# Performance work log

Measured on AMD Instinct MI355X. Metric: run time of the kernel, lower is better.

Reference implementation:

```python
"""One layer of a chunk-causal hybrid streaming-encoder trunk (Hymba-style parallel head groups).

Inputs:
  x   (BATCH, SEQ, D_MODEL)      residual stream
  mem (BATCH, MEM_LEN, D_MODEL)  fixed memory tokens for cross-attention
  plus per-layer parameters stacked along a leading DEPTH axis.
Output: (BATCH, SEQ, D_MODEL).

Per layer (sandwich RMSNorm around every sub-layer):
  1. token mixing: ONE combined input projection whose columns are partitioned into
     head group A (sliding-window GQA with learned attention sinks, chunk-banded, NoPE)
     and head group B (HGRN2 gated linear recurrence with state expansion, chunkwise form);
     group outputs concatenated, ONE output projection.
  2. cross-attention (4 heads) into the memory tokens.
  3. dense SwiGLU FFN.
"""
import jax, jax.numpy as jnp
from jax import lax
import numpy as np

D_MODEL = 1024
BATCH = 8
SEQ = 4096
DEPTH = 1

CHUNK = 64
D_MIX = D_MODEL
SWA_HEAD_DIM = 64
SWA_HEADS = (D_MIX // 2) // SWA_HEAD_DIM
SWA_KV_HEADS = 2
SWA_WIDTH = SWA_HEADS * SWA_HEAD_DIM
SWA_KV_WIDTH = SWA_KV_HEADS * SWA_HEAD_DIM
WINDOW = 128
WINDOW_CHUNKS = WINDOW // CHUNK
HGRN_HEAD_DIM = 128
HGRN_WIDTH = D_MIX - SWA_WIDTH
HGRN_HEADS = HGRN_WIDTH // HGRN_HEAD_DIM
IN_SIZES = (SWA_WIDTH, SWA_KV_WIDTH, SWA_KV_WIDTH,
            HGRN_WIDTH, HGRN_WIDTH, HGRN_WIDTH, HGRN_WIDTH)
D_IN = sum(IN_SIZES)
IN_SPLITS = [int(v) for v in np.cumsum(IN_SIZES)[:-1]]
MEM_LEN = 256
XATTN_HEADS = 4
XATTN_HEAD_DIM = D_MODEL // XATTN_HEADS
D_FF = ((8 * D_MODEL // 3 + 255) // 256) * 256
RMS_EPS = 1e-6
NEG_INF = -1e30


def rms_norm(x, g):
    xf = x.astype(jnp.float32)
    y = xf * lax.rsqrt(jnp.mean(xf * xf, axis=-1, keepdims=True) + RMS_EPS)
    return (y * g.astype(jnp.float32)).astype(x.dtype)


def swa_with_sinks(q, k, v, sinks):
    """Chunk-banded sliding-window GQA with per-head sink logits (NoPE).
    q (B,T,Hq,Dh), k/v (B,T,Hkv,Dh), sinks (Hq,). A frame in chunk c reads every frame of
    chunks c-WINDOW_CHUNKS .. c. Returns (B,T,Hq*Dh)."""
    B, T, Hq, Dh = q.shape
    Hkv = k.shape[2]
    G = Hq // Hkv
    NC = T // CHUNK
    WC = WINDOW_CHUNKS
    L = (WC + 1) * CHUNK
    qc = q.reshape(B, NC, CHUNK, Hkv, G, Dh)
    pad = ((0, 0), (WC * CHUNK, 0), (0, 0), (0, 0))
    kc = jnp.pad(k, pad).reshape(B, NC + WC, CHUNK, Hkv, Dh)
    vc = jnp.pad(v, pad).reshape(B, NC + WC, CHUNK, Hkv, Dh)
    kband = jnp.concatenate([kc[:, j:j + NC] for j in range(WC + 1)], axis=2)
    vband = jnp.concatenate([vc[:, j:j + NC] for j in range(WC + 1)], axis=2)
    band_chunk = jnp.arange(NC)[:, None] - WC + jnp.arange(WC + 1)[None, :]
    valid = jnp.repeat(band_chunk >= 0, CHUNK, axis=1)
    s = jnp.einsum('bnqhgd,bnkhd->bnhgqk', qc, kband).astype(jnp.float32) * (Dh ** -0.5)
    s = jnp.where(valid[None, :, None, None, None, :], s, NEG_INF)
    sink = jnp.broadcast_to(sinks.astype(jnp.float32).reshape(1, 1, Hkv, G, 1, 1),
                            (B, NC, Hkv, G, CHUNK, 1))
    p = jax.nn.softmax(jnp.concatenate([s, sink], axis=-1), axis=-1)[..., :L]
    o = jnp.einsum('bnhgqk,bnkhd->bnqhgd', p.astype(v.dtype), vband)
    return o.reshape(B, T, Hq * Dh)


def hgrn2(q, f_logit, i, g, lb, onorm_g):
    """HGRN2 recurrence in chunkwise form.
    q, f_logit (B,T,H,Dk); i, g (B,T,H,Dv); lb (H,Dk) lower bound; onorm_g (Dv,).
    f = lb + (1-lb) sigmoid(f_logit), k = 1-f,
    S_t = diag(f_t) S_{t-1} + k_t i_t^T,  o_t = S_t^T q_t,
    output = RMSNorm(o) * silu(g). Returns (B,T,H*Dv)."""
    B, T, H, Dk = q.shape
    Dv = i.shape[-1]
    NC = T // CHUNK
    f32 = jnp.float32
    qf = jax.nn.silu(q.astype(f32)) * (Dk ** -0.5)
    lbf = lb.astype(f32)
    f = lbf + (1.0 - lbf) * jax.nn.sigmoid(f_logit.astype(f32))
    kf = 1.0 - f
    logf = jnp.log(f)

    def chunks(a):
        return a.reshape(B, NC, CHUNK, H, a.shape[-1]).transpose(0, 3, 1, 2, 4)

    qc, kc, vc, lc = chunks(qf), chunks(kf), chunks(i.astype(f32)), chunks(logf)
    b = jnp.cumsum(lc, axis=3)
    b_mid = b[:, :, :, CHUNK // 2 - 1:CHUNK // 2]
    b_last = b[:, :, :, CHUNK - 1:CHUNK]
    A = jnp.einsum('bhnqd,bhnkd->bhnqk', qc * jnp.exp(b - b_mid), kc * jnp.exp(b_mid - b))
    causal = jnp.tril(jnp.ones((CHUNK, CHUNK), dtype=bool))
    A = jnp.where(causal, A, 0.0)
    o_intra = jnp.einsum('bhnqk,bhnkv->bhnqv', A, vc)
    kv = jnp.einsum('bhnkd,bhnkv->bhndv', kc * jnp.exp(b_last - b), vc)
    decay = jnp.exp(b_last[:, :, :, 0, :])

    def step(S, inp):
        d, u = inp
        return d[..., None] * S + u, S

    S0 = jnp.zeros((B, H, Dk, Dv), f32)
    _, S_prev = lax.scan(step, S0, (jnp.moveaxis(decay, 2, 0), jnp.moveaxis(kv, 2, 0)))
    S_prev = jnp.moveaxis(S_prev, 0, 2)
    o_inter = jnp.einsum('bhnqd,bhndv->bhnqv', qc * jnp.exp(b), S_prev)
    o = (o_intra + o_inter).transpose(0, 2, 3, 1, 4).reshape(B, T, H, Dv)
    o = rms_norm(o, onorm_g) * jax.nn.silu(g.astype(f32))
    return o.reshape(B, T, H * Dv).astype(q.dtype)


def cross_attention(u, m, wq, wk, wv, wo):
    """u (B,T,D) queries, m (B,M,D) normalised memory; 4-head NoPE attention."""
    B, T, _ = u.shape
    M = m.shape[1]
    q = (u @ wq).reshape(B, T, XATTN_HEADS, XATTN_HEAD_DIM)
    k = (m @ wk).reshape(B, M, XATTN_HEADS, XATTN_HEAD_DIM)
    v = (m @ wv).reshape(B, M, XATTN_HEADS, XATTN_HEAD_DIM)
    s = jnp.einsum('bthd,bmhd->bhtm', q, k).astype(jnp.float32) * (XATTN_HEAD_DIM ** -0.5)
    p = jax.nn.softmax(s, axis=-1).astype(v.dtype)
    o = jnp.einsum('bhtm,bmhd->bthd', p, v).reshape(B, T, D_MODEL)
    return o @ wo


def setup_inputs(seed: int = 0) -> dict:
    key = jax.random.key(seed)
    ks = jax.random.split(key, 24)
    f32 = jnp.float32

    def nrm(k, shape, scale):
        return jax.random.normal(k, shape, f32) * scale

    def gain(k, shape):
        return 1.0 + 0.05 * jax.random.normal(k, shape, f32)

    return {
        "x": nrm(ks[0], (BATCH, SEQ, D_MODEL), 1.0),
        "mem": nrm(ks[1], (BATCH, MEM_LEN, D_MODEL), 1.0),
        "w_in": nrm(ks[2], (DEPTH, D_MODEL, D_IN), D_MODEL ** -0.5),
        "sinks": nrm(ks[3], (DEPTH, SWA_HEADS), 0.5),
        "hgrn_lb": nrm(ks[4], (DEPTH + 1, HGRN_WIDTH), 0.1),
        "hgrn_onorm": gain(ks[5], (DEPTH, HGRN_HEAD_DIM)),
        "w_out": nrm(ks[6], (DEPTH, D_MIX, D_MODEL), D_MIX ** -0.5),
        "g_mix_pre": gain(ks[7], (DEPTH, D_MODEL)),
        "g_mix_post": gain(ks[8], (DEPTH, D_MODEL)),
        "g_mem": gain(ks[9], (DEPTH, D_MODEL)),
        "g_x_pre": gain(ks[10], (DEPTH, D_MODEL)),
        "g_x_post": gain(ks[11], (DEPTH, D_MODEL)),
        "wq_x": nrm(ks[12], (DEPTH, D_MODEL, D_MODEL), D_MODEL ** -0.5),
        "wk_x": nrm(ks[13], (DEPTH, D_MODEL, D_MODEL), D_MODEL ** -0.5),
        "wv_x": nrm(ks[14], (DEPTH, D_MODEL, D_MODEL), D_MODEL ** -0.5),
        "wo_x": nrm(ks[15], (DEPTH, D_MODEL, D_MODEL), D_MODEL ** -0.5),
        "g_ffn_pre": gain(ks[16], (DEPTH, D_MODEL)),
        "g_ffn_post": gain(ks[17], (DEPTH, D_MODEL)),
        "w_gate": nrm(ks[18], (DEPTH, D_MODEL, D_FF), D_MODEL ** -0.5),
        "w_up": nrm(ks[19], (DEPTH, D_MODEL, D_FF), D_MODEL ** -0.5),
        "w_down": nrm(ks[20], (DEPTH, D_FF, D_MODEL), D_FF ** -0.5),
    }


def reference(x, mem, w_in, sinks, hgrn_lb, hgrn_onorm, w_out, g_mix_pre, g_mix_post,
              g_mem, g_x_pre, g_x_post, wq_x, wk_x, wv_x, wo_x, g_ffn_pre, g_ffn_post,
              w_gate, w_up, w_down):
    B, T, _ = x.shape
    lb_all = jnp.cumsum(jax.nn.softmax(hgrn_lb.astype(jnp.float32), axis=0), axis=0)
    h = x
    for l in range(DEPTH):
        u = rms_norm(h, g_mix_pre[l])
        z = u @ w_in[l]
        qa, ka, va, qh, fh, ih, gh = jnp.split(z, IN_SPLITS, axis=-1)
        ya = swa_with_sinks(qa.reshape(B, T, SWA_HEADS, SWA_HEAD_DIM),
                            ka.reshape(B, T, SWA_KV_HEADS, SWA_HEAD_DIM),
                            va.reshape(B, T, SWA_KV_HEADS, SWA_HEAD_DIM),
                            sinks[l])
        hv = HGRN_WIDTH // HGRN_HEADS
        yh = hgrn2(qh.reshape(B, T, HGRN_HEADS, HGRN_HEAD_DIM),
                   fh.reshape(B, T, HGRN_HEADS, HGRN_HEAD_DIM),
                   ih.reshape(B, T, HGRN_HEADS, hv),
                   gh.reshape(B, T, HGRN_HEADS, hv),
                   lb_all[l].reshape(HGRN_HEADS, HGRN_HEAD_DIM),
                   hgrn_onorm[l])
        y = jnp.concatenate([ya, yh.astype(ya.dtype)], axis=-1) @ w_out[l]
        h = h + rms_norm(y, g_mix_post[l])
        u = rms_norm(h, g_x_pre[l])
        m = rms_norm(mem, g_mem[l])
        y = cross_attention(u, m, wq_x[l], wk_x[l], wv_x[l], wo_x[l])
        h = h + rms_norm(y, g_x_post[l])
        u = rms_norm(h, g_ffn_pre[l])
        y = (jax.nn.silu(u @ w_gate[l]) * (u @ w_up[l])) @ w_down[l]
        h = h + rms_norm(y, g_ffn_post[l])
    return h
```

## Files before the change

kernel.hip:

```cpp
#include <hip/hip_runtime.h>
#include <hip/hip_cooperative_groups.h>
#include <cstdio>
#include <cstdint>
namespace cg = cooperative_groups;

#define LAS __attribute__((address_space(3)))
#define GAS __attribute__((address_space(1)))
typedef unsigned short bf16_t;
typedef short bf16x8 __attribute__((ext_vector_type(8)));
typedef short s16x4 __attribute__((ext_vector_type(4)));
typedef float f32x2 __attribute__((ext_vector_type(2)));
typedef float f32x4 __attribute__((ext_vector_type(4)));
typedef float f32x16 __attribute__((ext_vector_type(16)));
typedef unsigned u32x2 __attribute__((ext_vector_type(2)));
typedef unsigned u32x4 __attribute__((ext_vector_type(4)));
typedef __bf16 bf16x2_t __attribute__((ext_vector_type(2)));

#ifndef MK_PER_PHASE
#define MK_PER_PHASE 0
#endif

constexpr int BATCH = 8, T = 4096, D = 1024, M = BATCH * T;
constexpr int DIN = 2816, DFF = 2816, MEM = 256, MROWS = BATCH * MEM;
constexpr int ZQA = 0, ZKA = 512, ZVA = 640, ZQB = 768, ZFB = 1280, ZIB = 1792, ZGB = 2304;
constexpr float RMS_EPS = 1e-6f;
constexpr int NWAVES = 8, NTHREADS = 512;

constexpr size_t MiB = 1u << 20;
constexpr size_t WS_WIN = 2 * MiB;
constexpr size_t WS_WOUT = 8 * MiB;
constexpr size_t WS_WQB = 10 * MiB;
constexpr size_t WS_WKV = 12 * MiB;
constexpr size_t WS_WOT = 16 * MiB;
constexpr size_t WS_WGU = 18 * MiB;
constexpr size_t WS_WD = 30 * MiB;
constexpr size_t WS_MN = 36 * MiB;
constexpr size_t WS_KV = 40 * MiB;
constexpr size_t WS_MC = 48 * MiB;
constexpr size_t WS_VW = 64 * MiB;
constexpr size_t WS_U = 96 * MiB;
constexpr size_t WS_P = 160 * MiB;
constexpr size_t WS_Z = 224 * MiB;
constexpr size_t WS_END = 400 * MiB;
constexpr size_t WS_Y12 = WS_Z;
constexpr size_t WS_Y3 = WS_U;

constexpr int RING_BYTES = 131072;
constexpr int XS_OFF = RING_BYTES;
constexpr int LDS_BYTES = 147456;

__device__ __forceinline__ unsigned pk2(float lo, float hi) { f32x2 v = {lo, hi}; bf16x2_t b = __builtin_convertvector(v, bf16x2_t); return __builtin_bit_cast(unsigned, b); }
__device__ __forceinline__ float bf_lo(unsigned u) { return __uint_as_float(u << 16); }
__device__ __forceinline__ float bf_hi(unsigned u) { return __uint_as_float(u & 0xffff0000u); }
__device__ __forceinline__ float wave_sum(float v) {
#pragma unroll
    for (int o = 1; o < 64; o <<= 1) v += __shfl_xor(v, o);
    return v;
}
__device__ __forceinline__ float fast_exp2(float x) { return __builtin_amdgcn_exp2f(x); }
__device__ __forceinline__ float fast_rcp(float x) { return __builtin_amdgcn_rcpf(x); }
__device__ __forceinline__ float sigmoidf_(float x) { return fast_rcp(1.0f + fast_exp2(-1.4426950408889634f * x)); }
#define LDS_WAIT() asm volatile("s_waitcnt lgkmcnt(0)" ::: "memory")
#define MFMA32(a, b, c) __builtin_amdgcn_mfma_f32_32x32x16_bf16((a), (b), (c), 0, 0, 0)

namespace pg8 {
constexpr int BM = 256, BK = 64, HALF = 128, HTB = HALF * BK * 2, NXCD = 8, WGM = 8;
__host__ __device__ __forceinline__ int lds_byte(int r, int c) { const int st = (r >> 4) * 2 + (c >> 5), rr = r & 15, cc = c & 31, ob = rr * 64 + cc * 2; return st * 1024 + (ob ^ (((ob >> 9) & 1) << 5)); }
__host__ __device__ __forceinline__ void stage_rc(int b, int& R, int& C) { const int st = b / 1024, sb = b % 1024, swz = sb ^ (((sb >> 9) & 1) << 5); R = (st >> 1) * 16 + swz / 64; C = (st & 1) * 32 + (swz % 64) / 2; }
__host__ __device__ __forceinline__ int perm32(int rho) { const int n = rho >> 4, i = rho & 15; return 8 * (i >> 2) + 4 * n + (i & 3); }

struct Unit { int pm, pn, kind; };

__device__ __forceinline__ void tile_of(int L, int nM, int nN, int& pm, int& pn) {
    const int nwg = nM * nN; int wgid = L;
    { const int q = nwg / NXCD, r = nwg % NXCD, xcd = wgid % NXCD, off = wgid / NXCD; wgid = (xcd < r ? xcd * (q + 1) : r * (q + 1) + (xcd - r) * q) + off; }
    const int nig = WGM * nN, gid = wgid / nig, fm = gid * WGM, gsz = (nM - fm) < WGM ? (nM - fm) : WGM;
    pm = fm + ((wgid % nig) % gsz); pn = (wgid % nig) / gsz;
}
struct OrderMN {
    int nM, nN, G, c;
    __device__ __forceinline__ bool next(int i, Unit& u) const { const int L = i * G + c; if (c < 0 || L >= nM * nN) return false; tile_of(L, nM, nN, u.pm, u.pn); u.kind = 0; return true; }
};
struct OrderG1 {
    int G, c;
    __device__ __forceinline__ bool next(int i, Unit& u) const {
        const int L = i * G + c;
        if (L < 128 * 11) { tile_of(L, 128, 11, u.pm, u.pn); u.kind = 0; return true; }
        const int L2 = L - 128 * 11; if (L2 >= 64) return false;
        u.pm = L2 >> 3; u.pn = L2 & 7; u.kind = 1; return true;
    }
};
struct OrderLin {
    int nM, nN, G, c;
    __device__ __forceinline__ bool next(int i, Unit& u) const { const int L = i * G + c; if (c < 0 || L >= nM * nN) return false; u.pm = L / nN; u.pn = L % nN; u.kind = 0; return true; }
};

struct ProbPlain { const bf16_t* A; const bf16_t* Bt; int K, lda, ldb;
    __device__ __forceinline__ const char* a_ptr(const Unit& u) const { return (const char*)(A + (size_t)u.pm * 256 * lda); }
    __device__ __forceinline__ const char* b_ptr(const Unit& u) const { return (const char*)(Bt + (size_t)u.pn * 256 * ldb); } };
struct ProbG1 { const bf16_t* A0; const bf16_t* B0; const bf16_t* A1; const bf16_t* B1; int K, lda, ldb;
    __device__ __forceinline__ const char* a_ptr(const Unit& u) const { return (const char*)((u.kind ? A1 : A0) + (size_t)u.pm * 256 * lda); }
    __device__ __forceinline__ const char* b_ptr(const Unit& u) const { return (const char*)((u.kind ? B1 : B0) + (size_t)u.pn * 256 * ldb); } };
struct ProbBatchB { const bf16_t* A; const bf16_t* Bt; int K, lda, ldb;
    __device__ __forceinline__ const char* a_ptr(const Unit& u) const { return (const char*)(A + (size_t)u.pm * 256 * lda); }
    __device__ __forceinline__ const char* b_ptr(const Unit& u) const { return (const char*)(Bt + (size_t)(u.pm >> 4) * 1024 * 1024 + (size_t)u.pn * 256 * ldb); } };
struct ProbMcat { const bf16_t* KV; const bf16_t* WqB; int K, lda, ldb;
    __device__ __forceinline__ const char* a_ptr(const Unit& u) const { return (const char*)(KV + (size_t)(u.pm >> 2) * 256 * 2048 + (u.pm & 3) * 256); }
    __device__ __forceinline__ const char* b_ptr(const Unit& u) const { return (const char*)(WqB + (size_t)u.pn * 256 * 1024 + (u.pm & 3) * 256); } };
struct ProbVW { const bf16_t* WoT; const bf16_t* KV; int K, lda, ldb;
    __device__ __forceinline__ const char* a_ptr(const Unit& u) const { return (const char*)(WoT + (size_t)(u.pm & 3) * 256 * 1024 + u.pn * 256); }
    __device__ __forceinline__ const char* b_ptr(const Unit& u) const { return (const char*)(KV + (size_t)(u.pm >> 2) * 256 * 2048 + 1024 + u.pn * 256); } };

struct EpiBf16 {
    static constexpr bool PERM = true, NEEDS_BAR = false;
    bf16_t* O0; int ldc0; bf16_t* O1; int ldc1;
    __device__ __forceinline__ void operator()(f32x4 (&acc)[2][2][4][2], const Unit& u, int wr, int wc, int fr, int fq, LAS unsigned char*) const {
        bf16_t* O = u.kind ? O1 : O0; const int ldc = u.kind ? ldc1 : ldc0;
        const int row0 = u.pm * BM + wr * 64 + fr, col0 = u.pn * BM + wc * 32 + 8 * fq;
#pragma unroll
        for (int ai = 0; ai < 2; ++ai)
#pragma unroll
            for (int m = 0; m < 4; ++m) { bf16_t* rowp = O + (size_t)(row0 + ai * HALF + m * 16) * ldc + col0;
#pragma unroll
                for (int bj = 0; bj < 2; ++bj) { const f32x4 v0 = acc[ai][bj][m][0], v1 = acc[ai][bj][m][1];
                    u32x4 w; w.x = pk2(v0[0], v0[1]); w.y = pk2(v0[2], v0[3]); w.z = pk2(v1[0], v1[1]); w.w = pk2(v1[2], v1[3]);
                    *(u32x4*)(rowp + bj * HALF) = w; } }
// ... 213 lines not shown
            u32x2* o8 = (u32x2*)(uout + (size_t)m * D) + lane;
#pragma unroll
            for (int j = 0; j < 4; ++j) { u32x2 w; w.x = pk2(hv[j].x * r2 * gq[j].x, hv[j].y * r2 * gq[j].y); w.y = pk2(hv[j].z * r2 * gq[j].z, hv[j].w * r2 * gq[j].w); o8[64 * j] = w; }
        }
    }
}

__device__ __forceinline__ void swa_item(LAS unsigned char* lds, const bf16_t* Z, bf16_t* YM, const float* sinks, int item, int tid) {
    const int kvh = item & 1, n = (item >> 1) & 63, b = item >> 7;
    const int wave = tid >> 6, lane = tid & 63, r = lane & 31, h = lane >> 5;
    constexpr int KST = 144, VST = 392;
    LAS unsigned char* Ks = lds;
    LAS unsigned char* Vt = lds + 192 * KST;
    const long tok0 = (long)b * T + (long)(n - 2) * 64;
    for (int id = tid; id < 1536; id += NTHREADS) {
        const int key = id >> 3, c = id & 7; const int ch = n - 2 + (key >> 6);
        u32x4 kq = {0u, 0u, 0u, 0u}, vq = {0u, 0u, 0u, 0u};
        if (ch >= 0) { const bf16_t* row = Z + (size_t)(tok0 + key) * DIN; kq = *(const u32x4*)(row + ZKA + kvh * 64 + c * 8); vq = *(const u32x4*)(row + ZVA + kvh * 64 + c * 8); }
        *(LAS u32x4*)(Ks + key * KST + c * 16) = kq;
#pragma unroll
        for (int i = 0; i < 8; ++i) { const unsigned w = vq[i >> 1]; *(LAS unsigned short*)(Vt + (c * 8 + i) * VST + key * 2) = (unsigned short)((i & 1) ? (w >> 16) : (w & 0xffffu)); }
    }
    const int hq = kvh * 4 + (wave >> 1);
    const size_t tq = (size_t)b * T + n * 64 + (wave & 1) * 32 + r;
    bf16x8 qf[4];
#pragma unroll
    for (int s = 0; s < 4; ++s) qf[s] = *(const bf16x8*)(Z + tq * DIN + ZQA + hq * 64 + 16 * s + 8 * h);
    const float sink = sinks[hq];
    __syncthreads();
    f32x16 st[6];
#pragma unroll
    for (int kt = 0; kt < 6; ++kt) {
#pragma unroll
        for (int i = 0; i < 16; ++i) st[kt][i] = 0.f;
#pragma unroll
        for (int s = 0; s < 4; ++s) { const bf16x8 a = *(const LAS bf16x8*)(Ks + (kt * 32 + r) * KST + (16 * s + 8 * h) * 2); st[kt] = MFMA32(a, qf[s], st[kt]); }
    }
    const bool v0 = n >= 2, v1 = n >= 1;
    float mx = sink;
#pragma unroll
    for (int kt = 0; kt < 6; ++kt) { const bool valid = kt < 2 ? v0 : (kt < 4 ? v1 : true);
        if (valid) {
#pragma unroll
            for (int i = 0; i < 16; ++i) { st[kt][i] *= 0.125f; mx = fmaxf(mx, st[kt][i]); } } }
    mx = fmaxf(mx, __shfl_xor(mx, 32));
    float sum = 0.f;
#pragma unroll
    for (int kt = 0; kt < 6; ++kt) { const bool valid = kt < 2 ? v0 : (kt < 4 ? v1 : true);
#pragma unroll
        for (int i = 0; i < 16; ++i) { const float p = valid ? fast_exp2((st[kt][i] - mx) * 1.4426950408889634f) : 0.f; st[kt][i] = p; sum += p; } }
    sum += __shfl_xor(sum, 32);
    sum += fast_exp2((sink - mx) * 1.4426950408889634f);
    const float inv = 1.0f / sum;
    f32x16 o[2];
#pragma unroll
    for (int dt = 0; dt < 2; ++dt)
#pragma unroll
        for (int i = 0; i < 16; ++i) o[dt][i] = 0.f;
#pragma unroll
    for (int kt = 0; kt < 6; ++kt)
#pragma unroll
        for (int s = 0; s < 2; ++s) {
            u32x4 pw; pw.x = pk2(st[kt][8 * s + 0], st[kt][8 * s + 1]); pw.y = pk2(st[kt][8 * s + 2], st[kt][8 * s + 3]); pw.z = pk2(st[kt][8 * s + 4], st[kt][8 * s + 5]); pw.w = pk2(st[kt][8 * s + 6], st[kt][8 * s + 7]);
            const bf16x8 pb = __builtin_bit_cast(bf16x8, pw);
#pragma unroll
            for (int dt = 0; dt < 2; ++dt) {
                const LAS unsigned char* vp = Vt + (dt * 32 + r) * VST + (kt * 32 + 16 * s + 4 * h) * 2;
                u32x4 aw; const u32x2 a0 = *(const LAS u32x2*)vp, a1 = *(const LAS u32x2*)(vp + 16); aw.x = a0.x; aw.y = a0.y; aw.z = a1.x; aw.w = a1.y;
                o[dt] = MFMA32(__builtin_bit_cast(bf16x8, aw), pb, o[dt]);
            }
        }
    bf16_t* orow = YM + tq * D + hq * 64;
#pragma unroll
    for (int dt = 0; dt < 2; ++dt)
#pragma unroll
        for (int g = 0; g < 4; ++g) { u32x2 w; w.x = pk2(o[dt][4 * g] * inv, o[dt][4 * g + 1] * inv); w.y = pk2(o[dt][4 * g + 2] * inv, o[dt][4 * g + 3] * inv);
            *(u32x2*)(orow + 32 * dt + 8 * g + 4 * h) = w; }
    __syncthreads();
}

constexpr int HG_QD = 0, HG_KD = 17408, HG_QB = 34816, HG_KLT = 52224, HG_IT = 70656, HG_AM = 89088, HG_OB1 = 98304, HG_PART = 132096, HG_DEC = 136192;
constexpr int HG_OB0 = 0;
constexpr int RS = 272, TS = 144, OS = 528;
static_assert(HG_DEC + 512 <= LDS_BYTES, "hgrn lds");
__device__ __forceinline__ void hgrn_seq(LAS unsigned char* lds, const bf16_t* Z, bf16_t* YM, const float* lbp, const float* onorm, int bh, int tid) {
    const int b = bh >> 2, hh = bh & 3;
    const int wave = tid >> 6, lane = tid & 63, r = lane & 31, h = lane >> 5;
    const int cp = tid & 63, rg = tid >> 6;
    float lbv[2];
#pragma unroll
    for (int e = 0; e < 2; ++e) { const float a0 = lbp[hh * 128 + 2 * cp + e], a1 = lbp[512 + hh * 128 + 2 * cp + e]; lbv[e] = 1.0f / (1.0f + __expf(a1 - a0)); }
    const int vt = wave & 3, dh = wave >> 2;
    f32x16 S[2];
#pragma unroll
    for (int i = 0; i < 16; ++i) { S[0][i] = 0.f; S[1][i] = 0.f; }
    const int nt_ = tid >> 3, nseg = tid & 7;
    f32x4 og[4];
#pragma unroll
    for (int j = 0; j < 4; ++j) og[j] = *(const f32x4*)(onorm + nseg * 16 + 4 * j);
    LAS float* PART = (LAS float*)(lds + HG_PART);
    LAS float* DEC = (LAS float*)(lds + HG_DEC);
    for (int c = 0; c < 64; ++c) {
        const size_t tokc = (size_t)b * T + (size_t)c * 64;
        unsigned qv[8], fv[8], iv[8];
#pragma unroll
        for (int i = 0; i < 8; ++i) { const bf16_t* row = Z + (tokc + rg * 8 + i) * DIN + hh * 128 + 2 * cp;
            qv[i] = *(const unsigned*)(row + ZQB); fv[i] = *(const unsigned*)(row + ZFB); iv[i] = *(const unsigned*)(row + ZIB); }
        float cs[2][8], kk[2][8];
#pragma unroll
        for (int e = 0; e < 2; ++e) { float run = 0.f;
#pragma unroll
            for (int i = 0; i < 8; ++i) { const float fl = e ? bf_hi(fv[i]) : bf_lo(fv[i]); const float f = lbv[e] + (1.0f - lbv[e]) * sigmoidf_(fl);
                run += __builtin_amdgcn_logf(f); cs[e][i] = run; kk[e][i] = 1.0f - f; }
            PART[rg * 128 + 2 * cp + e] = run; }
        __syncthreads();
        {
            u32x4 itw[2];
#pragma unroll
            for (int e = 0; e < 2; ++e) {
                itw[e].x = e ? ((iv[0] >> 16) | (iv[1] & 0xffff0000u)) : ((iv[0] & 0xffffu) | (iv[1] << 16));
                itw[e].y = e ? ((iv[2] >> 16) | (iv[3] & 0xffff0000u)) : ((iv[2] & 0xffffu) | (iv[3] << 16));
                itw[e].z = e ? ((iv[4] >> 16) | (iv[5] & 0xffff0000u)) : ((iv[4] & 0xffffu) | (iv[5] << 16));
                itw[e].w = e ? ((iv[6] >> 16) | (iv[7] & 0xffff0000u)) : ((iv[6] & 0xffffu) | (iv[7] << 16));
                *(LAS u32x4*)(lds + HG_IT + (2 * cp + e) * TS + rg * 16) = itw[e];
            }
            float qd[2][8], qb[2][8], kd[2][8], kl[2][8];
#pragma unroll
            for (int e = 0; e < 2; ++e) { const int d = 2 * cp + e;
                float offs = 0.f, bmid = 0.f, blast = 0.f;
#pragma unroll
                for (int q = 0; q < 8; ++q) { const float p = PART[q * 128 + d]; offs += (q < rg) ? p : 0.f; bmid += (q < 4) ? p : 0.f; blast += p; }
                const float cM = fast_exp2(bmid), cL = fast_exp2(blast - bmid);
                if (rg == 0) DEC[d] = fast_exp2(blast);
#pragma unroll
                for (int i = 0; i < 8; ++i) { const float bb = offs + cs[e][i]; const float e1 = fast_exp2(bb - bmid), e2 = fast_exp2(bmid - bb);
                    const float q = e ? bf_hi(qv[i]) : bf_lo(qv[i]); const float sq = q * sigmoidf_(q) * 0.08838834764831845f;
                    qd[e][i] = sq * e1; qb[e][i] = qd[e][i] * cM; kd[e][i] = kk[e][i] * e2; kl[e][i] = kd[e][i] * cL; }
                u32x4 w; w.x = pk2(kl[e][0], kl[e][1]); w.y = pk2(kl[e][2], kl[e][3]); w.z = pk2(kl[e][4], kl[e][5]); w.w = pk2(kl[e][6], kl[e][7]);
                *(LAS u32x4*)(lds + HG_KLT + d * TS + rg * 16) = w;
            }
#pragma unroll
            for (int i = 0; i < 8; ++i) { const int t = rg * 8 + i;
                *(LAS unsigned*)(lds + HG_QD + t * RS + cp * 4) = pk2(qd[0][i], qd[1][i]);
                *(LAS unsigned*)(lds + HG_QB + t * RS + cp * 4) = pk2(qb[0][i], qb[1][i]);
                *(LAS unsigned*)(lds + HG_KD + t * RS + cp * 4) = pk2(kd[0][i], kd[1][i]); }
        }
        __syncthreads();
        if (wave < 4) {
            const int tt = (wave == 0) ? 0 : 1, ttp = (wave == 2) ? 1 : 0;
            f32x16 a;
#pragma unroll
            for (int i = 0; i < 16; ++i) a[i] = 0.f;
            const int tq_ = (wave == 3) ? 0 : tt, tp_ = (wave == 3) ? 1 : ttp;
            if (wave < 3) {
#pragma unroll
                for (int s = 0; s < 8; ++s) {
                    const bf16x8 ka = *(const LAS bf16x8*)(lds + HG_KD + (32 * tp_ + r) * RS + (16 * s + 8 * h) * 2);
                    const bf16x8 qb_ = *(const LAS bf16x8*)(lds + HG_QD + (32 * tq_ + r) * RS + (16 * s + 8 * h) * 2);
                    a = MFMA32(ka, qb_, a);
                }
            }
            const int t = 32 * tq_ + r;
#pragma unroll
            for (int g = 0; g < 4; ++g) { float x[4];
#pragma unroll
                for (int j = 0; j < 4; ++j) { const int tp = 32 * tp_ + 8 * g + 4 * h + j; x[j] = (tp <= t) ? a[4 * g + j] : 0.f; }
                u32x2 w; w.x = pk2(x[0], x[1]); w.y = pk2(x[2], x[3]);
                *(LAS u32x2*)(lds + HG_AM + t * TS + (32 * tp_ + 8 * g + 4 * h) * 2) = w; }
        }
        __syncthreads();
        {
            f32x16 o[2];
#pragma unroll
            for (int tt = 0; tt < 2; ++tt) {
#pragma unroll
                for (int i = 0; i < 16; ++i) o[tt][i] = 0.f;
#pragma unroll
                for (int s = 0; s < 2; ++s) {
                    const bf16x8 aa = *(const LAS bf16x8*)(lds + HG_AM + (32 * tt + r) * TS + (32 * dh + 16 * s + 8 * h) * 2);
                    const bf16x8 ib = *(const LAS bf16x8*)(lds + HG_IT + (32 * vt + r) * TS + (32 * dh + 16 * s + 8 * h) * 2);
                    o[tt] = MFMA32(aa, ib, o[tt]);
                }
            }
#pragma unroll
            for (int dt = 0; dt < 2; ++dt)
#pragma unroll
                for (int s = 0; s < 2; ++s) {
                    u32x4 sw; sw.x = pk2(S[dt][8 * s + 0], S[dt][8 * s + 1]); sw.y = pk2(S[dt][8 * s + 2], S[dt][8 * s + 3]); sw.z = pk2(S[dt][8 * s + 4], S[dt][8 * s + 5]); sw.w = pk2(S[dt][8 * s + 6], S[dt][8 * s + 7]);
                    const bf16x8 sb = __builtin_bit_cast(bf16x8, sw);
#pragma unroll
                    for (int tt = 0; tt < 2; ++tt) {
                        const LAS unsigned char* qp = lds + HG_QB + (32 * tt + r) * RS + (64 * dh + 32 * dt + 16 * s + 4 * h) * 2;
                        u32x4 aw; const u32x2 a0 = *(const LAS u32x2*)qp, a1 = *(const LAS u32x2*)(qp + 16); aw.x = a0.x; aw.y = a0.y; aw.z = a1.x; aw.w = a1.y;
                        o[tt] = MFMA32(__builtin_bit_cast(bf16x8, aw), sb, o[tt]);
                    }
                }
#pragma unroll
            for (int dt = 0; dt < 2; ++dt) {
#pragma unroll
                for (int i = 0; i < 16; ++i) S[dt][i] *= DEC[64 * dh + 32 * dt + (i & 3) + 8 * (i >> 2) + 4 * h];
#pragma unroll
                for (int s = 0; s < 4; ++s) {
                    const bf16x8 ka = *(const LAS bf16x8*)(lds + HG_KLT + (64 * dh + 32 * dt + r) * TS + (16 * s + 8 * h) * 2);
                    const bf16x8 ib = *(const LAS bf16x8*)(lds + HG_IT + (32 * vt + r) * TS + (16 * s + 8 * h) * 2);
                    S[dt] = MFMA32(ka, ib, S[dt]);
                }
            }
            LAS unsigned char* ob = lds + (dh ? HG_OB1 : HG_OB0);
#pragma unroll
            for (int tt = 0; tt < 2; ++tt)
#pragma unroll
                for (int i = 0; i < 16; ++i) *(LAS float*)(ob + (32 * tt + (i & 3) + 8 * (i >> 2) + 4 * h) * OS + (32 * vt + r) * 4) = o[tt][i];
        }
        __syncthreads();
        {
            f32x4 ov[4]; float ss = 0.f;
#pragma unroll
            for (int j = 0; j < 4; ++j) { const f32x4 a = *(const LAS f32x4*)(lds + HG_OB0 + nt_ * OS + (nseg * 16 + 4 * j) * 4), bq = *(const LAS f32x4*)(lds + HG_OB1 + nt_ * OS + (nseg * 16 + 4 * j) * 4);
                ov[j] = a + bq; ss += (ov[j].x * ov[j].x + ov[j].y * ov[j].y) + (ov[j].z * ov[j].z + ov[j].w * ov[j].w); }
            ss += __shfl_xor(ss, 1); ss += __shfl_xor(ss, 2); ss += __shfl_xor(ss, 4);
            const float rstd = 1.0f / sqrtf(ss * (1.f / 128.f) + RMS_EPS);
            const bf16_t* grow = Z + (tokc + nt_) * DIN + ZGB + hh * 128 + nseg * 16;
            const u32x4 g0 = *(const u32x4*)grow, g1 = *(const u32x4*)(grow + 8);
            float gf[16];
#pragma unroll
            for (int j = 0; j < 4; ++j) { gf[2 * j] = bf_lo(g0[j]); gf[2 * j + 1] = bf_hi(g0[j]); gf[8 + 2 * j] = bf_lo(g1[j]); gf[8 + 2 * j + 1] = bf_hi(g1[j]); }
            float y[16];
#pragma unroll
            for (int j = 0; j < 4; ++j)
#pragma unroll
                for (int q = 0; q < 4; ++q) { const float g = gf[4 * j + q]; y[4 * j + q] = ov[j][q] * rstd * og[j][q] * (g * sigmoidf_(g)); }
            u32x4 w0, w1;
            w0.x = pk2(y[0], y[1]); w0.y = pk2(y[2], y[3]); w0.z = pk2(y[4], y[5]); w0.w = pk2(y[6], y[7]);
            w1.x = pk2(y[8], y[9]); w1.y = pk2(y[10], y[11]); w1.z = pk2(y[12], y[13]); w1.w = pk2(y[14], y[15]);
            bf16_t* orow = YM + (tokc + nt_) * D + 512 + hh * 128 + nseg * 16;
            *(u32x4*)orow = w0; *(u32x4*)(orow + 8) = w1;
        }
    }
    __syncthreads();
}

constexpr int NPH = 11;
__global__ void __launch_bounds__(NTHREADS, 2) fwd_kernel(Args args) {
    extern __shared__ __attribute__((aligned(16))) unsigned char lds_raw[];
    LAS unsigned char* lds = (LAS unsigned char*)lds_raw;
    LAS unsigned char* xs = lds + XS_OFF;
    const int tid = threadIdx.x, lane = tid & 63, wave = __builtin_amdgcn_readfirstlane(tid >> 6);
    const int G = gridDim.x, bx = blockIdx.x;
    const int gw = bx * NWAVES + wave, NGW = G * NWAVES;
    unsigned char* ws = args.ws;
    bf16_t* WinT = (bf16_t*)(ws + WS_WIN); bf16_t* WoutT = (bf16_t*)(ws + WS_WOUT); bf16_t* WqB = (bf16_t*)(ws + WS_WQB); bf16_t* WkvT = (bf16_t*)(ws + WS_WKV);
    bf16_t* WoT = (bf16_t*)(ws + WS_WOT); bf16_t* WguT = (bf16_t*)(ws + WS_WGU); bf16_t* WdT = (bf16_t*)(ws + WS_WD);
    bf16_t* MN = (bf16_t*)(ws + WS_MN); bf16_t* KV = (bf16_t*)(ws + WS_KV); bf16_t* MC = (bf16_t*)(ws + WS_MC); bf16_t* VW = (bf16_t*)(ws + WS_VW);
    bf16_t* U = (bf16_t*)(ws + WS_U); bf16_t* P = (bf16_t*)(ws + WS_P); bf16_t* Z = (bf16_t*)(ws + WS_Z);
    float* Y12 = (float*)(ws + WS_Y12); float* Y3 = (float*)(ws + WS_Y3);
    const int lo = args.ph_lo, hi = args.ph_hi;
    cg::grid_group grid = cg::this_grid();
#ifndef PH_MASK
#define PH_MASK 0xfff
#endif
#define IN(k) (((PH_MASK >> (k)) & 1) && lo <= (k) && (k) < hi)
#define SEAM(k) do { if (IN(k) && IN((k) + 1)) grid.sync(); } while (0)

    if (IN(0)) {
        LAS float* scr = (LAS float*)(lds + wave * 16384);
        constexpr int I_IN = 16 * 88, I_SQ = 16 * 32, I_FF = 16 * 88, I_DN = 44 * 32;
        constexpr int NIT = I_IN + 4 * I_SQ + 2 * I_FF + I_DN;
        for (int it = gw; it < NIT; it += NGW) {
            int q = it;
            if (q < I_IN) { const int kb = q / 88, nb = q % 88; transpose_item(args.in[I_WIN], DIN, WinT, D, 64 * kb, 32 * nb, 32 * nb, 1.f, scr, lane); continue; } q -= I_IN;
            if (q < I_SQ) { const int kb = q / 32, nb = q % 32; transpose_item(args.in[I_WOUT], D, WoutT, D, 64 * kb, 32 * nb, 32 * nb, 1.f, scr, lane); continue; } q -= I_SQ;
            if (q < I_SQ) { const int kb = q / 32, nb = q % 32; transpose_item(args.in[I_WK], D, WkvT, D, 64 * kb, 32 * nb, 32 * nb, 1.f, scr, lane); continue; } q -= I_SQ;
            if (q < I_SQ) { const int kb = q / 32, nb = q % 32; transpose_item(args.in[I_WV], D, WkvT, D, 64 * kb, 32 * nb, 1024 + 32 * nb, 1.f, scr, lane); continue; } q -= I_SQ;
            if (q < I_SQ) { const int kb = q / 32, nb = q % 32; transpose_item(args.in[I_WO], D, WoT, D, 64 * kb, 32 * nb, 32 * nb, 1.f, scr, lane); continue; } q -= I_SQ;
            if (q < I_FF) { const int kb = q / 88, nb = q % 88, n0 = 32 * nb; transpose_item(args.in[I_WGATE], DFF, WguT, D, 64 * kb, n0, 256 * (n0 >> 7) + (n0 & 127), 1.f, scr, lane); continue; } q -= I_FF;
            if (q < I_FF) { const int kb = q / 88, nb = q % 88, n0 = 32 * nb; transpose_item(args.in[I_WUP], DFF, WguT, D, 64 * kb, n0, 256 * (n0 >> 7) + 128 + (n0 & 127), 1.f, scr, lane); continue; } q -= I_FF;
            { const int kb = q / 32, nb = q % 32; transpose_item(args.in[I_WDOWN], D, WdT, DFF, 64 * kb, 32 * nb, 32 * nb, 1.f, scr, lane); }
        }
        for (int i = gw * 64 + lane; i < D * D / 4; i += NGW * 64) { const f32x4 v = ((const f32x4*)args.in[I_WQ])[i]; u32x2 w; w.x = pk2(v.x * 0.0625f, v.y * 0.0625f); w.y = pk2(v.z * 0.0625f, v.w * 0.0625f); ((u32x2*)WqB)[i] = w; }
        for (int m = gw; m < MROWS; m += NGW) rms_row_to_bf16(args.in[I_MEM] + (size_t)m * D, args.in[I_GMEM], MN + (size_t)m * D, lane);
        for (int m = gw; m < M; m += NGW) rms_row_to_bf16(args.in[I_X] + (size_t)m * D, args.in[I_GMIXPRE], U + (size_t)m * D, lane);
    }
    SEAM(0);
    if (IN(1)) {
        pg8::ProbG1 g{U, WinT, MN, WkvT, D, D, D}; pg8::OrderG1 S{G, bx}; pg8::EpiBf16 E{Z, DIN, KV, 2048};
        pg8::gemm_phase(lds, xs, g, S, E);
    }
    SEAM(1);
    if (IN(2)) {
        if (bx < 32 && G > 64) { hgrn_seq(lds, Z, P, args.in[I_LB], args.in[I_ONORM], bx, tid); }
        else {
            const int nsw = (G > 64) ? G - 32 : G, c = (G > 64) ? bx - 32 : bx;
            if (G <= 64) { for (int bh = bx; bh < 32; bh += G) hgrn_seq(lds, Z, P, args.in[I_LB], args.in[I_ONORM], bh, tid); }
            for (int it = c; it < 1024; it += nsw) swa_item(lds, Z, P, args.in[I_SINKS], it, tid);
        }
    }
    SEAM(2);
    if (IN(3)) {
#ifndef NO_MC
        { pg8::ProbMcat g{KV, WqB, args.k_small, 2048, 1024}; pg8::OrderLin S{32, 4, G, bx}; pg8::EpiBf16 E{MC, 1024, MC, 1024}; pg8::gemm_phase(lds, xs, g, S, E); }
#endif
#ifndef NO_VW
        { pg8::ProbVW g{WoT, KV, args.k_small, 1024, 2048}; pg8::OrderLin S{32, 4, G, (bx + G / 2) % G}; pg8::EpiBf16 E{VW, 1024, VW, 1024}; pg8::gemm_phase(lds, xs, g, S, E); }
#endif
#ifndef NO_G2
        pg8::ProbPlain g{P, WoutT, D, D, D}; pg8::OrderMN S{128, 4, G, bx}; pg8::EpiF32 E{Y12, D};
        pg8::gemm_phase(lds, xs, g, S, E);
#endif
    }
    SEAM(3);
    if (IN(4)) rownorm_pass(Y12, args.in[I_X], args.out, args.in[I_GMIXPOST], args.in[I_GXPRE], U, gw, NGW, lane);
    SEAM(4);
    if (IN(5)) {
        pg8::ProbBatchB g{U, MC, D, D, D}; pg8::OrderMN S{128, 4, G, bx}; pg8::EpiSoftmax E{P, D};
        pg8::gemm_phase(lds, xs, g, S, E);
    }
    SEAM(5);
    if (IN(6)) {
        pg8::ProbBatchB g{P, VW, D, D, D}; pg8::OrderMN S{128, 4, G, bx}; pg8::EpiF32 E{Y12, D};
        pg8::gemm_phase(lds, xs, g, S, E);
    }
    SEAM(6);
    if (IN(7)) rownorm_pass(Y12, args.out, args.out, args.in[I_GXPOST], args.in[I_GFFNPRE], U, gw, NGW, lane);
    SEAM(7);
    if (IN(8)) {
        pg8::ProbPlain g{U, WguT, D, D, D}; pg8::OrderMN S{128, 22, G, bx}; pg8::EpiSwiGLU E{Z, DFF};
        pg8::gemm_phase(lds, xs, g, S, E);
    }
    SEAM(8);
    if (IN(9)) {
        pg8::ProbPlain g{Z, WdT, DFF, DFF, DFF}; pg8::OrderMN S{128, 4, G, bx}; pg8::EpiF32 E{Y3, D};
        pg8::gemm_phase(lds, xs, g, S, E);
    }
    SEAM(9);
    if (IN(10)) rownorm_pass(Y3, args.out, args.out, args.in[I_GFFNPOST], nullptr, nullptr, gw, NGW, lane);
#undef IN
#undef SEAM
}

extern "C" void kernel_launch(void* const* d_in, const int* in_sizes, int n_in, void* d_out, int out_size, void* d_ws, size_t ws_size, hipStream_t stream) {
    static int grid = 0;
    if (grid == 0) {
        if (n_in != 21 || out_size != M * D || ws_size < WS_END) { fprintf(stderr, "kernel_launch: unexpected problem (n_in %d out %d ws %zu)\n", n_in, out_size, ws_size); grid = -1; return; }
        int dev = 0, cus = 0, per_cu = 0;
        hipGetDevice(&dev); hipDeviceGetAttribute(&cus, hipDeviceAttributeMultiprocessorCount, dev);
        if (hipFuncSetAttribute((const void*)fwd_kernel, hipFuncAttributeMaxDynamicSharedMemorySize, LDS_BYTES) != hipSuccess) { fprintf(stderr, "kernel_launch: hipFuncSetAttribute failed\n"); grid = -1; return; }
        hipOccupancyMaxActiveBlocksPerMultiprocessor(&per_cu, (const void*)fwd_kernel, NTHREADS, LDS_BYTES);
        (void)hipGetLastError();
        if (per_cu < 1) { fprintf(stderr, "kernel_launch: occupancy query says %d blocks per CU\n", per_cu); per_cu = 1; }
        grid = cus;
    }
    if (grid < 0) return;
    Args a{};
    for (int i = 0; i < 21; ++i) a.in[i] = (const float*)d_in[i];
    a.out = (float*)d_out; a.ws = (unsigned char*)d_ws; a.k_small = 256;
#if MK_PER_PHASE
    for (int p = 0; p < NPH; ++p) { a.ph_lo = p; a.ph_hi = p + 1; hipLaunchKernelGGL(fwd_kernel, dim3(grid), dim3(NTHREADS), LDS_BYTES, stream, a); }
#else
    a.ph_lo = 0; a.ph_hi = NPH;
    void* kargs[] = {&a};
    hipError_t e = hipLaunchCooperativeKernel((const void*)fwd_kernel, dim3(grid), dim3(NTHREADS), kargs, LDS_BYTES, stream);
    if (e != hipSuccess) fprintf(stderr, "cooperative launch failed: %s (grid %d)\n", hipGetErrorString(e), grid);
#endif
}
```

Before: 1.894 ms.

## Split HGRN chunk preprocessing into a parallel phase before the sequential scan

Moves the per-chunk HGRN2 gate math, decay factors and intra-chunk masked attention out of the 32 serial scan blocks into a new grid-wide phase over all 2048 (batch, head, chunk) items. Results go to a workspace buffer. The sequential scan then only reloads these precomputed tiles, prefetched two chunks ahead, and hoists the output-gate load. This shortens the critical path of the 32 scan blocks that bound the mixing phase. The cost is an extra grid barrier, about 84 MiB more workspace traffic, and a larger workspace requirement.

```diff
diff --git a/kernel.hip b/kernel.hip
--- a/kernel.hip
+++ b/kernel.hip
@@ -41,7 +41,9 @@
 constexpr size_t WS_U = 96 * MiB;
 constexpr size_t WS_P = 160 * MiB;
 constexpr size_t WS_Z = 224 * MiB;
-constexpr size_t WS_END = 400 * MiB;
+constexpr size_t WS_REC = 400 * MiB;
+constexpr size_t WS_IT = WS_U;
+constexpr size_t WS_END = 484 * MiB;
 constexpr size_t WS_Y12 = WS_Z;
 constexpr size_t WS_Y3 = WS_U;
 
@@ -421,14 +423,98 @@
 constexpr int HG_QD = 0, HG_KD = 17408, HG_QB = 34816, HG_KLT = 52224, HG_IT = 70656, HG_AM = 89088, HG_OB1 = 98304, HG_PART = 132096, HG_DEC = 136192;
 constexpr int HG_OB0 = 0;
 constexpr int RS = 272, TS = 144, OS = 528;
+constexpr int RECB = 41984;
 static_assert(HG_DEC + 512 <= LDS_BYTES, "hgrn lds");
-__device__ __forceinline__ void hgrn_seq(LAS unsigned char* lds, const bf16_t* Z, bf16_t* YM, const float* lbp, const float* onorm, int bh, int tid) {
-    const int b = bh >> 2, hh = bh & 3;
+__device__ __forceinline__ void hgrn_prep_item(LAS unsigned char* lds, const bf16_t* Z, const float* lbp, unsigned char* REC, unsigned char* ITG, int item, int tid) {
+    const int c = item & 63, bh = item >> 6, b = bh >> 2, hh = bh & 3;
     const int wave = tid >> 6, lane = tid & 63, r = lane & 31, h = lane >> 5;
     const int cp = tid & 63, rg = tid >> 6;
     float lbv[2];
 #pragma unroll
     for (int e = 0; e < 2; ++e) { const float a0 = lbp[hh * 128 + 2 * cp + e], a1 = lbp[512 + hh * 128 + 2 * cp + e]; lbv[e] = 1.0f / (1.0f + __expf(a1 - a0)); }
+    LAS float* PART = (LAS float*)(lds + HG_PART);
+    LAS float* DEC = (LAS float*)(lds + HG_DEC);
+    const size_t tokc = (size_t)b * T + (size_t)c * 64;
+    unsigned qv[8], fv[8], iv[8];
+#pragma unroll
+    for (int i = 0; i < 8; ++i) { const bf16_t* row = Z + (tokc + rg * 8 + i) * DIN + hh * 128 + 2 * cp;
+        qv[i] = *(const unsigned*)(row + ZQB); fv[i] = *(const unsigned*)(row + ZFB); iv[i] = *(const unsigned*)(row + ZIB); }
+    float cs[2][8], kk[2][8];
+#pragma unroll
+    for (int e = 0; e < 2; ++e) { float run = 0.f;
+#pragma unroll
+        for (int i = 0; i < 8; ++i) { const float fl = e ? bf_hi(fv[i]) : bf_lo(fv[i]); const float f = lbv[e] + (1.0f - lbv[e]) * sigmoidf_(fl);
+            run += __builtin_amdgcn_logf(f); cs[e][i] = run; kk[e][i] = 1.0f - f; }
+        PART[rg * 128 + 2 * cp + e] = run; }
+    __syncthreads();
+    {
+        u32x4 itw[2];
+#pragma unroll
+        for (int e = 0; e < 2; ++e) {
+            itw[e].x = e ? ((iv[0] >> 16) | (iv[1] & 0xffff0000u)) : ((iv[0] & 0xffffu) | (iv[1] << 16));
+            itw[e].y = e ? ((iv[2] >> 16) | (iv[3] & 0xffff0000u)) : ((iv[2] & 0xffffu) | (iv[3] << 16));
+            itw[e].z = e ? ((iv[4] >> 16) | (iv[5] & 0xffff0000u)) : ((iv[4] & 0xffffu) | (iv[5] << 16));
+            itw[e].w = e ? ((iv[6] >> 16) | (iv[7] & 0xffff0000u)) : ((iv[6] & 0xffffu) | (iv[7] << 16));
+            *(LAS u32x4*)(lds + HG_IT + (2 * cp + e) * TS + rg * 16) = itw[e];
+        }
+        float qd[2][8], qb[2][8], kd[2][8], kl[2][8];
+#pragma unroll
+        for (int e = 0; e < 2; ++e) { const int d = 2 * cp + e;
+            float offs = 0.f, bmid = 0.f, blast = 0.f;
+#pragma unroll
+            for (int q = 0; q < 8; ++q) { const float p = PART[q * 128 + d]; offs += (q < rg) ? p : 0.f; bmid += (q < 4) ? p : 0.f; blast += p; }
+            const float cM = fast_exp2(bmid), cL = fast_exp2(blast - bmid);
+            if (rg == 0) DEC[d] = fast_exp2(blast);
+#pragma unroll
+            for (int i = 0; i < 8; ++i) { const float bb = offs + cs[e][i]; const float e1 = fast_exp2(bb - bmid), e2 = fast_exp2(bmid - bb);
+                const float q = e ? bf_hi(qv[i]) : bf_lo(qv[i]); const float sq = q * sigmoidf_(q) * 0.08838834764831845f;
+                qd[e][i] = sq * e1; qb[e][i] = qd[e][i] * cM; kd[e][i] = kk[e][i] * e2; kl[e][i] = kd[e][i] * cL; }
+            u32x4 w; w.x = pk2(kl[e][0], kl[e][1]); w.y = pk2(kl[e][2], kl[e][3]); w.z = pk2(kl[e][4], kl[e][5]); w.w = pk2(kl[e][6], kl[e][7]);
+            *(LAS u32x4*)(lds + HG_KLT + d * TS + rg * 16) = w;
+        }
+#pragma unroll
+        for (int i = 0; i < 8; ++i) { const int t = rg * 8 + i;
+            *(LAS unsigned*)(lds + HG_QD + t * RS + cp * 4) = pk2(qd[0][i], qd[1][i]);
+            *(LAS unsigned*)(lds + HG_QB + t * RS + cp * 4) = pk2(qb[0][i], qb[1][i]);
+            *(LAS unsigned*)(lds + HG_KD + t * RS + cp * 4) = pk2(kd[0][i], kd[1][i]); }
+    }
+    __syncthreads();
+    if (wave < 4) {
+        const int tq_ = (wave == 0 || wave == 3) ? 0 : 1, tp_ = (wave == 2 || wave == 3) ? 1 : 0;
+        f32x16 a;
+#pragma unroll
+        for (int i = 0; i < 16; ++i) a[i] = 0.f;
+        if (wave < 3) {
+#pragma unroll
+            for (int s = 0; s < 8; ++s) {
+                const bf16x8 ka = *(const LAS bf16x8*)(lds + HG_KD + (32 * tp_ + r) * RS + (16 * s + 8 * h) * 2);
+                const bf16x8 qb_ = *(const LAS bf16x8*)(lds + HG_QD + (32 * tq_ + r) * RS + (16 * s + 8 * h) * 2);
+                a = MFMA32(ka, qb_, a);
+            }
+        }
+        const int t = 32 * tq_ + r;
+#pragma unroll
+        for (int g = 0; g < 4; ++g) { float x[4];
+#pragma unroll
+            for (int j = 0; j < 4; ++j) { const int tp = 32 * tp_ + 8 * g + 4 * h + j; x[j] = (tp <= t) ? a[4 * g + j] : 0.f; }
+            u32x2 w; w.x = pk2(x[0], x[1]); w.y = pk2(x[2], x[3]);
+            *(LAS u32x2*)(lds + HG_AM + t * TS + (32 * tp_ + 8 * g + 4 * h) * 2) = w; }
+    }
+    __syncthreads();
+    unsigned char* rec = REC + (size_t)item * RECB; unsigned char* itg = ITG + (size_t)item * 16384;
+#pragma unroll
+    for (int k = 0; k < 2; ++k) { const int j = tid + 512 * k; *(u32x4*)(rec + j * 16) = *(const LAS u32x4*)(lds + HG_QB + (j >> 4) * RS + (j & 15) * 16); }
+#pragma unroll
+    for (int k = 0; k < 2; ++k) { const int j = tid + 512 * k; *(u32x4*)(rec + 16384 + j * 16) = *(const LAS u32x4*)(lds + HG_KLT + (j >> 3) * TS + (j & 7) * 16); }
+#pragma unroll
+    for (int k = 0; k < 2; ++k) { const int j = tid + 512 * k; *(u32x4*)(itg + j * 16) = *(const LAS u32x4*)(lds + HG_IT + (j >> 3) * TS + (j & 7) * 16); }
+    { const int j = tid; *(u32x4*)(rec + 32768 + j * 16) = *(const LAS u32x4*)(lds + HG_AM + (j >> 3) * TS + (j & 7) * 16); }
+    if (tid < 32) *(u32x4*)(rec + 40960 + tid * 16) = *(const LAS u32x4*)(lds + HG_DEC + tid * 16);
+}
+
+__device__ __forceinline__ void hgrn_seq(LAS unsigned char* lds, const bf16_t* Z, bf16_t* YM, const unsigned char* REC, const unsigned char* ITG, const float* onorm, int bh, int tid) {
+    const int b = bh >> 2, hh = bh & 3;
+    const int wave = tid >> 6, lane = tid & 63, r = lane & 31, h = lane >> 5;
     const int vt = wave & 3, dh = wave >> 2;
     f32x16 S[2];
 #pragma unroll
@@ -437,77 +523,24 @@
     f32x4 og[4];
 #pragma unroll
     for (int j = 0; j < 4; ++j) og[j] = *(const f32x4*)(onorm + nseg * 16 + 4 * j);
-    LAS float* PART = (LAS float*)(lds + HG_PART);
     LAS float* DEC = (LAS float*)(lds + HG_DEC);
+    u32x4 pre[7], pdec = {0u, 0u, 0u, 0u}, g0, g1;
+#define HG_LOAD(cc) do { const unsigned char* rec_ = REC + (size_t)(bh * 64 + (cc)) * RECB; const unsigned char* itg_ = ITG + (size_t)(bh * 64 + (cc)) * 16384; \
+        pre[0] = *(const u32x4*)(rec_ + tid * 16); pre[1] = *(const u32x4*)(rec_ + (tid + 512) * 16); \
+        pre[2] = *(const u32x4*)(rec_ + 16384 + tid * 16); pre[3] = *(const u32x4*)(rec_ + 16384 + (tid + 512) * 16); \
+        pre[4] = *(const u32x4*)(itg_ + tid * 16); pre[5] = *(const u32x4*)(itg_ + (tid + 512) * 16); \
+        pre[6] = *(const u32x4*)(rec_ + 32768 + tid * 16); if (tid < 32) pdec = *(const u32x4*)(rec_ + 40960 + tid * 16); } while (0)
+#define HG_PUT() do { \
+        *(LAS u32x4*)(lds + HG_QB + (tid >> 4) * RS + (tid & 15) * 16) = pre[0]; *(LAS u32x4*)(lds + HG_QB + ((tid + 512) >> 4) * RS + (tid & 15) * 16) = pre[1]; \
+        *(LAS u32x4*)(lds + HG_KLT + (tid >> 3) * TS + (tid & 7) * 16) = pre[2]; *(LAS u32x4*)(lds + HG_KLT + ((tid + 512) >> 3) * TS + (tid & 7) * 16) = pre[3]; \
+        *(LAS u32x4*)(lds + HG_IT + (tid >> 3) * TS + (tid & 7) * 16) = pre[4]; *(LAS u32x4*)(lds + HG_IT + ((tid + 512) >> 3) * TS + (tid & 7) * 16) = pre[5]; \
+        *(LAS u32x4*)(lds + HG_AM + (tid >> 3) * TS + (tid & 7) * 16) = pre[6]; if (tid < 32) *(LAS u32x4*)(lds + HG_DEC + tid * 16) = pdec; } while (0)
+    HG_LOAD(0); HG_PUT();
+    __syncthreads();
+    HG_LOAD(1);
     for (int c = 0; c < 64; ++c) {
         const size_t tokc = (size_t)b * T + (size_t)c * 64;
-        unsigned qv[8], fv[8], iv[8];
-#pragma unroll
-        for (int i = 0; i < 8; ++i) { const bf16_t* row = Z + (tokc + rg * 8 + i) * DIN + hh * 128 + 2 * cp;
-            qv[i] = *(const unsigned*)(row + ZQB); fv[i] = *(const unsigned*)(row + ZFB); iv[i] = *(const unsigned*)(row + ZIB); }
-        float cs[2][8], kk[2][8];
-#pragma unroll
-        for (int e = 0; e < 2; ++e) { float run = 0.f;
-#pragma unroll
-            for (int i = 0; i < 8; ++i) { const float fl = e ? bf_hi(fv[i]) : bf_lo(fv[i]); const float f = lbv[e] + (1.0f - lbv[e]) * sigmoidf_(fl);
-                run += __builtin_amdgcn_logf(f); cs[e][i] = run; kk[e][i] = 1.0f - f; }
-            PART[rg * 128 + 2 * cp + e] = run; }
-        __syncthreads();
-        {
-            u32x4 itw[2];
-#pragma unroll
-            for (int e = 0; e < 2; ++e) {
-                itw[e].x = e ? ((iv[0] >> 16) | (iv[1] & 0xffff0000u)) : ((iv[0] & 0xffffu) | (iv[1] << 16));
-                itw[e].y = e ? ((iv[2] >> 16) | (iv[3] & 0xffff0000u)) : ((iv[2] & 0xffffu) | (iv[3] << 16));
-                itw[e].z = e ? ((iv[4] >> 16) | (iv[5] & 0xffff0000u)) : ((iv[4] & 0xffffu) | (iv[5] << 16));
-                itw[e].w = e ? ((iv[6] >> 16) | (iv[7] & 0xffff0000u)) : ((iv[6] & 0xffffu) | (iv[7] << 16));
-                *(LAS u32x4*)(lds + HG_IT + (2 * cp + e) * TS + rg * 16) = itw[e];
-            }
-            float qd[2][8], qb[2][8], kd[2][8], kl[2][8];
-#pragma unroll
-            for (int e = 0; e < 2; ++e) { const int d = 2 * cp + e;
-                float offs = 0.f, bmid = 0.f, blast = 0.f;
-#pragma unroll
-                for (int q = 0; q < 8; ++q) { const float p = PART[q * 128 + d]; offs += (q < rg) ? p : 0.f; bmid += (q < 4) ? p : 0.f; blast += p; }
-                const float cM = fast_exp2(bmid), cL = fast_exp2(blast - bmid);
-                if (rg == 0) DEC[d] = fast_exp2(blast);
-#pragma unroll
-                for (int i = 0; i < 8; ++i) { const float bb = offs + cs[e][i]; const float e1 = fast_exp2(bb - bmid), e2 = fast_exp2(bmid - bb);
-                    const float q = e ? bf_hi(qv[i]) : bf_lo(qv[i]); const float sq = q * sigmoidf_(q) * 0.08838834764831845f;
-                    qd[e][i] = sq * e1; qb[e][i] = qd[e][i] * cM; kd[e][i] = kk[e][i] * e2; kl[e][i] = kd[e][i] * cL; }
-                u32x4 w; w.x = pk2(kl[e][0], kl[e][1]); w.y = pk2(kl[e][2], kl[e][3]); w.z = pk2(kl[e][4], kl[e][5]); w.w = pk2(kl[e][6], kl[e][7]);
-                *(LAS u32x4*)(lds + HG_KLT + d * TS + rg * 16) = w;
-            }
-#pragma unroll
-            for (int i = 0; i < 8; ++i) { const int t = rg * 8 + i;
-                *(LAS unsigned*)(lds + HG_QD + t * RS + cp * 4) = pk2(qd[0][i], qd[1][i]);
-                *(LAS unsigned*)(lds + HG_QB + t * RS + cp * 4) = pk2(qb[0][i], qb[1][i]);
-                *(LAS unsigned*)(lds + HG_KD + t * RS + cp * 4) = pk2(kd[0][i], kd[1][i]); }
-        }
-        __syncthreads();
-        if (wave < 4) {
-            const int tt = (wave == 0) ? 0 : 1, ttp = (wave == 2) ? 1 : 0;
-            f32x16 a;
-#pragma unroll
-            for (int i = 0; i < 16; ++i) a[i] = 0.f;
-            const int tq_ = (wave == 3) ? 0 : tt, tp_ = (wave == 3) ? 1 : ttp;
-            if (wave < 3) {
-#pragma unroll
-                for (int s = 0; s < 8; ++s) {
-                    const bf16x8 ka = *(const LAS bf16x8*)(lds + HG_KD + (32 * tp_ + r) * RS + (16 * s + 8 * h) * 2);
-                    const bf16x8 qb_ = *(const LAS bf16x8*)(lds + HG_QD + (32 * tq_ + r) * RS + (16 * s + 8 * h) * 2);
-                    a = MFMA32(ka, qb_, a);
-                }
-            }
-            const int t = 32 * tq_ + r;
-#pragma unroll
-            for (int g = 0; g < 4; ++g) { float x[4];
-#pragma unroll
-                for (int j = 0; j < 4; ++j) { const int tp = 32 * tp_ + 8 * g + 4 * h + j; x[j] = (tp <= t) ? a[4 * g + j] : 0.f; }
-                u32x2 w; w.x = pk2(x[0], x[1]); w.y = pk2(x[2], x[3]);
-                *(LAS u32x2*)(lds + HG_AM + t * TS + (32 * tp_ + 8 * g + 4 * h) * 2) = w; }
-        }
-        __syncthreads();
+        { const bf16_t* grow = Z + (tokc + nt_) * DIN + ZGB + hh * 128 + nseg * 16; g0 = *(const u32x4*)grow; g1 = *(const u32x4*)(grow + 8); }
         {
             f32x16 o[2];
 #pragma unroll
@@ -552,6 +585,7 @@
                 for (int i = 0; i < 16; ++i) *(LAS float*)(ob + (32 * tt + (i & 3) + 8 * (i >> 2) + 4 * h) * OS + (32 * vt + r) * 4) = o[tt][i];
         }
         __syncthreads();
+        if (c < 63) { HG_PUT(); if (c < 62) HG_LOAD(c + 2); }
         {
             f32x4 ov[4]; float ss = 0.f;
 #pragma unroll
@@ -559,8 +593,6 @@
                 ov[j] = a + bq; ss += (ov[j].x * ov[j].x + ov[j].y * ov[j].y) + (ov[j].z * ov[j].z + ov[j].w * ov[j].w); }
             ss += __shfl_xor(ss, 1); ss += __shfl_xor(ss, 2); ss += __shfl_xor(ss, 4);
             const float rstd = 1.0f / sqrtf(ss * (1.f / 128.f) + RMS_EPS);
-            const bf16_t* grow = Z + (tokc + nt_) * DIN + ZGB + hh * 128 + nseg * 16;
-            const u32x4 g0 = *(const u32x4*)grow, g1 = *(const u32x4*)(grow + 8);
             float gf[16];
 #pragma unroll
             for (int j = 0; j < 4; ++j) { gf[2 * j] = bf_lo(g0[j]); gf[2 * j + 1] = bf_hi(g0[j]); gf[8 + 2 * j] = bf_lo(g1[j]); gf[8 + 2 * j + 1] = bf_hi(g1[j]); }
@@ -575,11 +607,13 @@
             bf16_t* orow = YM + (tokc + nt_) * D + 512 + hh * 128 + nseg * 16;
             *(u32x4*)orow = w0; *(u32x4*)(orow + 8) = w1;
         }
-    }
-    __syncthreads();
-}
-
-constexpr int NPH = 11;
+        __syncthreads();
+    }
+#undef HG_LOAD
+#undef HG_PUT
+}
+
+constexpr int NPH = 12;
 __global__ void __launch_bounds__(NTHREADS, 2) fwd_kernel(Args args) {
     extern __shared__ __attribute__((aligned(16))) unsigned char lds_raw[];
     LAS unsigned char* lds = (LAS unsigned char*)lds_raw;
@@ -626,16 +660,18 @@
         pg8::gemm_phase(lds, xs, g, S, E);
     }
     SEAM(1);
-    if (IN(2)) {
-        if (bx < 32 && G > 64) { hgrn_seq(lds, Z, P, args.in[I_LB], args.in[I_ONORM], bx, tid); }
+    if (IN(2)) { for (int it = bx; it < 2048; it += G) hgrn_prep_item(lds, Z, args.in[I_LB], ws + WS_REC, ws + WS_IT, it, tid); }
+    SEAM(2);
+    if (IN(3)) {
+        if (bx < 32 && G > 64) { hgrn_seq(lds, Z, P, ws + WS_REC, ws + WS_IT, args.in[I_ONORM], bx, tid); }
         else {
             const int nsw = (G > 64) ? G - 32 : G, c = (G > 64) ? bx - 32 : bx;
-            if (G <= 64) { for (int bh = bx; bh < 32; bh += G) hgrn_seq(lds, Z, P, args.in[I_LB], args.in[I_ONORM], bh, tid); }
+            if (G <= 64) { for (int bh = bx; bh < 32; bh += G) hgrn_seq(lds, Z, P, ws + WS_REC, ws + WS_IT, args.in[I_ONORM], bh, tid); }
             for (int it = c; it < 1024; it += nsw) swa_item(lds, Z, P, args.in[I_SINKS], it, tid);
         }
     }
-    SEAM(2);
-    if (IN(3)) {
+    SEAM(3);
+    if (IN(4)) {
 #ifndef NO_MC
         { pg8::ProbMcat g{KV, WqB, args.k_small, 2048, 1024}; pg8::OrderLin S{32, 4, G, bx}; pg8::EpiBf16 E{MC, 1024, MC, 1024}; pg8::gemm_phase(lds, xs, g, S, E); }
 #endif
@@ -647,32 +683,32 @@
         pg8::gemm_phase(lds, xs, g, S, E);
 #endif
     }
-    SEAM(3);
-    if (IN(4)) rownorm_pass(Y12, args.in[I_X], args.out, args.in[I_GMIXPOST], args.in[I_GXPRE], U, gw, NGW, lane);
     SEAM(4);
-    if (IN(5)) {
+    if (IN(5)) rownorm_pass(Y12, args.in[I_X], args.out, args.in[I_GMIXPOST], args.in[I_GXPRE], U, gw, NGW, lane);
+    SEAM(5);
+    if (IN(6)) {
         pg8::ProbBatchB g{U, MC, D, D, D}; pg8::OrderMN S{128, 4, G, bx}; pg8::EpiSoftmax E{P, D};
         pg8::gemm_phase(lds, xs, g, S, E);
     }
-    SEAM(5);
-    if (IN(6)) {
+    SEAM(6);
+    if (IN(7)) {
         pg8::ProbBatchB g{P, VW, D, D, D}; pg8::OrderMN S{128, 4, G, bx}; pg8::EpiF32 E{Y12, D};
         pg8::gemm_phase(lds, xs, g, S, E);
     }
-    SEAM(6);
-    if (IN(7)) rownorm_pass(Y12, args.out, args.out, args.in[I_GXPOST], args.in[I_GFFNPRE], U, gw, NGW, lane);
     SEAM(7);
-    if (IN(8)) {
+    if (IN(8)) rownorm_pass(Y12, args.out, args.out, args.in[I_GXPOST], args.in[I_GFFNPRE], U, gw, NGW, lane);
+    SEAM(8);
+    if (IN(9)) {
         pg8::ProbPlain g{U, WguT, D, D, D}; pg8::OrderMN S{128, 22, G, bx}; pg8::EpiSwiGLU E{Z, DFF};
         pg8::gemm_phase(lds, xs, g, S, E);
     }
-    SEAM(8);
-    if (IN(9)) {
+    SEAM(9);
+    if (IN(10)) {
         pg8::ProbPlain g{Z, WdT, DFF, DFF, DFF}; pg8::OrderMN S{128, 4, G, bx}; pg8::EpiF32 E{Y3, D};
         pg8::gemm_phase(lds, xs, g, S, E);
     }
-    SEAM(9);
-    if (IN(10)) rownorm_pass(Y3, args.out, args.out, args.in[I_GFFNPOST], nullptr, nullptr, gw, NGW, lane);
+    SEAM(10);
+    if (IN(11)) rownorm_pass(Y3, args.out, args.out, args.in[I_GFFNPOST], nullptr, nullptr, gw, NGW, lane);
 #undef IN
 #undef SEAM
 }
```

Result: faster. 1.781 ms (-5.9%).
